# Kernel optimization log

Hardware: AMD Instinct MI355X
Metric: run time of the kernel (lower is better)

Reference implementation:

```python
"""Hybrid diffusion / flow-matching backbone: 4 layers of a parallel-branch trunk.

Each layer: adaLN-modulated RMSNorm -> ONE combined input projection whose columns are
partitioned into (a) differential-attention heads (2-D axial rotary on latent tokens) and
(b) chunked spatial-gating MLP groups (gMLP style, 128-position chunks, bidirectional),
plus two per-channel sigmoid branch gates. Each branch is projected to D_MODEL, the branches
are merged by the sigmoid gates, then one output projection; gated residual add.
Then adaLN-modulated RMSNorm -> SwiGLU FFN -> gated residual add.
Context tokens are an un-noised prefix through the same weights, modulated by c_ctx,
reading only context; latent queries attend to all latent keys plus all context keys
in one softmax per map.

Inputs: x (BATCH, SEQ, D_MODEL), c (BATCH, D_MODEL), ctx (BATCH, CTX_LEN, D_MODEL),
c_ctx (D_MODEL,), per-layer parameters stacked on a leading DEPTH axis.
Output: (BATCH, SEQ, D_MODEL) latent stream after the final RMSNorm.
"""
import math
import jax, jax.numpy as jnp
from jax import lax

D_MODEL = 1024
BATCH = 16
SEQ = 2048
DEPTH = 4

CTX_LEN = 256
GRID_W = 64
ATTN_HEADS = 4
QK_DIM = 64
V_DIM = 2 * QK_DIM
ATTN_WIDTH = ATTN_HEADS * V_DIM
QK_WIDTH = ATTN_HEADS * 2 * QK_DIM
CHUNK = 128
SG_GROUPS = 4
SG_GROUP_DIM = 128
SG_WIDTH = SG_GROUPS * SG_GROUP_DIM
D_FF = ((8 * D_MODEL // 3 + 255) // 256) * 256
Q_BLOCK = 128
ROPE_THETA = 10000.0
EPS = 1e-6

K_OFF = 0
V_OFF = K_OFF + QK_WIDTH
Q_OFF = V_OFF + ATTN_WIDTH
U_OFF = Q_OFF + QK_WIDTH
SGV_OFF = U_OFF + SG_WIDTH
GATE_OFF = SGV_OFF + SG_WIDTH
IN_WIDTH = GATE_OFF + 2 * D_MODEL


def rms_norm(x, g):
    xf = x.astype(jnp.float32)
    y = xf * lax.rsqrt(jnp.mean(xf * xf, axis=-1, keepdims=True) + EPS)
    return (y * g.astype(jnp.float32)).astype(x.dtype)


def layer_norm(x, g):
    xf = x.astype(jnp.float32)
    mu = jnp.mean(xf, axis=-1, keepdims=True)
    var = jnp.mean(jnp.square(xf - mu), axis=-1, keepdims=True)
    return ((xf - mu) * lax.rsqrt(var + EPS) * g.astype(jnp.float32)).astype(x.dtype)


def modulate(h, shift, scale):
    return h * (1 + scale) + shift


def axial_rope_tables(n_tokens, dtype):
    rows = n_tokens // GRID_W
    row = jnp.broadcast_to(jnp.arange(rows)[:, None], (rows, GRID_W)).reshape(-1).astype(jnp.float32)
    col = jnp.broadcast_to(jnp.arange(GRID_W)[None, :], (rows, GRID_W)).reshape(-1).astype(jnp.float32)
    half = QK_DIM // 2
    inv = 1.0 / (ROPE_THETA ** (jnp.arange(0, half, 2, dtype=jnp.float32) / half))
    ang_r = row[:, None] * inv[None, :]
    ang_c = col[:, None] * inv[None, :]
    return (jnp.cos(ang_r).astype(dtype), jnp.sin(ang_r).astype(dtype),
            jnp.cos(ang_c).astype(dtype), jnp.sin(ang_c).astype(dtype))


def rotate(x, cos, sin):
    x1, x2 = jnp.split(x, 2, axis=-1)
    return jnp.concatenate([x1 * cos - x2 * sin, x2 * cos + x1 * sin], axis=-1)


def apply_rope2d(x, tables):
    cr, sr, cc, sc = [t[None, :, None, None, :] for t in tables]
    half = QK_DIM // 2
    return jnp.concatenate([rotate(x[..., :half], cr, sr), rotate(x[..., half:], cc, sc)], axis=-1)


def diff_softmax_attend(q, k, v, lam):
    s = jnp.einsum('bqhmd,bkhmd->bhmqk', q, k).astype(jnp.float32) * (QK_DIM ** -0.5)
    p = jax.nn.softmax(s, axis=-1)
    p = p[:, :, 0] - lam * p[:, :, 1]
    return jnp.einsum('bhqk,bkhd->bqhd', p.astype(v.dtype), v)


def latent_diff_attention(q, k_all, v_all, lam):
    B, S = q.shape[0], q.shape[1]
    nb = S // Q_BLOCK
    qb = q.reshape(B, nb, Q_BLOCK, ATTN_HEADS, 2, QK_DIM).swapaxes(0, 1)
    out = lax.map(lambda blk: diff_softmax_attend(blk, k_all, v_all, lam), qb)
    return out.swapaxes(0, 1).reshape(B, S, ATTN_HEADS, V_DIM)


def diff_head_out(o, subln_g, lam_init):
    B, T = o.shape[0], o.shape[1]
    return (rms_norm(o, subln_g) * (1.0 - lam_init)).reshape(B, T, ATTN_WIDTH)


def spatial_gating(u, v, norm_g, w_s, b_s):
    B, T = v.shape[0], v.shape[1]
    vc = layer_norm(v, norm_g).reshape(B, T // CHUNK, CHUNK, SG_GROUPS, SG_GROUP_DIM)
    mixed = jnp.einsum('gpq,bnqgd->bnpgd', w_s, vc) + b_s.T[None, None, :, :, None]
    return u * mixed.reshape(B, T, SG_WIDTH)


def merge_branches(attn, sg, gates, w_a, w_sg, w_o):
    ga, gb = jnp.split(jax.nn.sigmoid(gates), 2, axis=-1)
    return (ga * (attn @ w_a) + gb * (sg @ w_sg)) @ w_o


def swiglu(h, w_in, w_out):
    a, b = jnp.split(h @ w_in, 2, axis=-1)
    return (jax.nn.silu(a) * b) @ w_out


def qk_heads(p):
    return p.reshape(p.shape[0], p.shape[1], ATTN_HEADS, 2, QK_DIM)


def v_heads(p):
    return p.reshape(p.shape[0], p.shape[1], ATTN_HEADS, V_DIM)


def setup_inputs(seed: int = 0) -> dict:
    key = jax.random.key(seed)
    ks = jax.random.split(key, 24)
    f32 = jnp.float32
    nrm = lambda k, shape, s: jax.random.normal(k, shape, f32) * s
    return {
        'x': nrm(ks[0], (BATCH, SEQ, D_MODEL), 1.0),
        'c': nrm(ks[1], (BATCH, D_MODEL), 1.0),
        'ctx': nrm(ks[2], (BATCH, CTX_LEN, D_MODEL), 1.0),
        'c_ctx': nrm(ks[3], (D_MODEL,), 1.0),
        'ada_w': nrm(ks[4], (DEPTH, D_MODEL, 6 * D_MODEL), 0.5 * D_MODEL ** -0.5),
        'ada_b': nrm(ks[5], (DEPTH, 6 * D_MODEL), 0.02),
        'norm1_g': 1.0 + nrm(ks[6], (DEPTH, D_MODEL), 0.02),
        'w_in': nrm(ks[7], (DEPTH, D_MODEL, IN_WIDTH), D_MODEL ** -0.5),
        'lambda_q1': nrm(ks[8], (DEPTH, QK_DIM), 0.1),
        'lambda_k1': nrm(ks[9], (DEPTH, QK_DIM), 0.1),
        'lambda_q2': nrm(ks[10], (DEPTH, QK_DIM), 0.1),
        'lambda_k2': nrm(ks[11], (DEPTH, QK_DIM), 0.1),
        'subln_g': 1.0 + nrm(ks[12], (DEPTH, V_DIM), 0.02),
        'sg_norm_g': 1.0 + nrm(ks[13], (DEPTH, SG_WIDTH), 0.02),
        'sg_w': nrm(ks[14], (DEPTH, SG_GROUPS, CHUNK, CHUNK), CHUNK ** -0.5),
        'sg_b': 1.0 + nrm(ks[15], (DEPTH, SG_GROUPS, CHUNK), 0.01),
        'w_branch_attn': nrm(ks[16], (DEPTH, ATTN_WIDTH, D_MODEL), ATTN_WIDTH ** -0.5),
        'w_branch_sg': nrm(ks[17], (DEPTH, SG_WIDTH, D_MODEL), SG_WIDTH ** -0.5),
        'w_out': nrm(ks[18], (DEPTH, D_MODEL, D_MODEL), D_MODEL ** -0.5),
        'norm2_g': 1.0 + nrm(ks[19], (DEPTH, D_MODEL), 0.02),
        'w_ffn_in': nrm(ks[20], (DEPTH, D_MODEL, 2 * D_FF), D_MODEL ** -0.5),
        'w_ffn_out': nrm(ks[21], (DEPTH, D_FF, D_MODEL), D_FF ** -0.5),
        'final_g': 1.0 + nrm(ks[22], (D_MODEL,), 0.02),
    }


def reference(x, c, ctx, c_ctx, ada_w, ada_b, norm1_g, w_in, lambda_q1, lambda_k1,
              lambda_q2, lambda_k2, subln_g, sg_norm_g, sg_w, sg_b, w_branch_attn,
              w_branch_sg, w_out, norm2_g, w_ffn_in, w_ffn_out, final_g):
    S = x.shape[1]
    tables = axial_rope_tables(S, x.dtype)
    silu_c = jax.nn.silu(c)
    silu_cc = jax.nn.silu(c_ctx)
    x_l, x_c = x, ctx
    for i in range(DEPTH):
        last = i == DEPTH - 1
        mod_l = (silu_c @ ada_w[i] + ada_b[i])[:, None, :]
        mod_c = silu_cc @ ada_w[i] + ada_b[i]
        sh1_l, sc1_l, g1_l, sh2_l, sc2_l, g2_l = jnp.split(mod_l, 6, axis=-1)
        sh1_c, sc1_c, g1_c, sh2_c, sc2_c, g2_c = jnp.split(mod_c, 6, axis=-1)
        lam_init = 0.8 - 0.6 * math.exp(-0.3 * i)
        lam = (jnp.exp(jnp.sum(lambda_q1[i].astype(jnp.float32) * lambda_k1[i].astype(jnp.float32)))
               - jnp.exp(jnp.sum(lambda_q2[i].astype(jnp.float32) * lambda_k2[i].astype(jnp.float32)))
               + lam_init)

        h_l = modulate(rms_norm(x_l, norm1_g[i]), sh1_l, sc1_l)
        h_c = modulate(rms_norm(x_c, norm1_g[i]), sh1_c, sc1_c)
        p_l = h_l @ w_in[i]
        p_c = h_c @ (w_in[i][:, :Q_OFF] if last else w_in[i])

        k_c = qk_heads(p_c[..., K_OFF:V_OFF])
        v_c = v_heads(p_c[..., V_OFF:Q_OFF])
        k_l = apply_rope2d(qk_heads(p_l[..., K_OFF:V_OFF]), tables)
        v_l = v_heads(p_l[..., V_OFF:Q_OFF])
        q_l = apply_rope2d(qk_heads(p_l[..., Q_OFF:U_OFF]), tables)
        k_all = jnp.concatenate([k_c, k_l], axis=1)
        v_all = jnp.concatenate([v_c, v_l], axis=1)

        attn_l = diff_head_out(latent_diff_attention(q_l, k_all, v_all, lam), subln_g[i], lam_init)
        sg_l = spatial_gating(jax.nn.gelu(p_l[..., U_OFF:SGV_OFF]), jax.nn.gelu(p_l[..., SGV_OFF:GATE_OFF]),
                              sg_norm_g[i], sg_w[i], sg_b[i])
        mix_l = merge_branches(attn_l, sg_l, p_l[..., GATE_OFF:], w_branch_attn[i], w_branch_sg[i], w_out[i])
        x_l = x_l + g1_l * mix_l

        if not last:
            q_c = qk_heads(p_c[..., Q_OFF:U_OFF])
            attn_c = diff_head_out(diff_softmax_attend(q_c, k_c, v_c, lam), subln_g[i], lam_init)
            sg_c = spatial_gating(jax.nn.gelu(p_c[..., U_OFF:SGV_OFF]), jax.nn.gelu(p_c[..., SGV_OFF:GATE_OFF]),
                                  sg_norm_g[i], sg_w[i], sg_b[i])
            mix_c = merge_branches(attn_c, sg_c, p_c[..., GATE_OFF:], w_branch_attn[i], w_branch_sg[i], w_out[i])
            x_c = x_c + g1_c * mix_c

        f_l = swiglu(modulate(rms_norm(x_l, norm2_g[i]), sh2_l, sc2_l), w_ffn_in[i], w_ffn_out[i])
        x_l = x_l + g2_l * f_l
        if not last:
            f_c = swiglu(modulate(rms_norm(x_c, norm2_g[i]), sh2_c, sc2_c), w_ffn_in[i], w_ffn_out[i])
            x_c = x_c + g2_c * f_c

    return rms_norm(x_l, final_g)
```

## Files before the change

kernel.hip:

```cpp
#include <hip/hip_runtime.h>
#include <hip/hip_cooperative_groups.h>
#include <cstdio>
#include <cstdint>
#include <cmath>
namespace cg = cooperative_groups;
#ifndef COOP
#define COOP 1
#endif
namespace pg8 {
#define PG8_LAS __attribute__((address_space(3)))
typedef unsigned short bf16_t;
typedef short bf16x8 __attribute__((ext_vector_type(8)));
typedef float f32x4 __attribute__((ext_vector_type(4)));
typedef unsigned u32x4 __attribute__((ext_vector_type(4)));
constexpr int BM = 256, BK = 64, HALF = 128, HTB = HALF * BK * 2  , STAGE_BYTES = 8 * HTB, NXCD = 8, WGM = 8;

__host__ __device__ __forceinline__ int lds_byte(int r, int c) { const int st = (r >> 4) * 2 + (c >> 5), rr = r & 15, cc = c & 31, ob = rr * 64 + cc * 2; return st * 1024 + (ob ^ (((ob >> 9) & 1) << 5)); }
__host__ __device__ __forceinline__ void stage_rc(int b, int& R, int& C) { const int st = b / 1024, sb = b % 1024, swz = sb ^ (((sb >> 9) & 1) << 5); R = (st >> 1) * 16 + swz / 64; C = (st & 1) * 32 + (swz % 64) / 2; }
__host__ __device__ __forceinline__ int perm32(int rho) { const int n = rho >> 4, i = rho & 15; return 8 * (i >> 2) + 4 * n + (i & 3); }

struct Unit { int pm, pn; };
struct Gemm { const bf16_t* A; const bf16_t* Bt; int M, N, K; };

struct StaticOrder {
    int nM, nN, nwg, G, c;
    __host__ __device__ void init(int M, int N, int G_, int c_) { nM = M / BM; nN = N / BM; nwg = nM * nN; G = G_; c = c_; }
    __host__ __device__ bool next(int i, Unit& u) const {
        const long L = (long)i * G + c; if (L >= nwg) return false;
        int wgid = (int)L; { const int q = nwg / NXCD, r = nwg % NXCD, xcd = wgid % NXCD, off = wgid / NXCD; wgid = (xcd < r ? xcd * (q + 1) : r * (q + 1) + (xcd - r) * q) + off; }
        const int nig = WGM * nN, gid = wgid / nig, fm = gid * WGM, gsz = (nM - fm) < WGM ? (nM - fm) : WGM;
// ... 120 lines not shown
#undef PG8_LDB
#undef PG8_MMA
#undef PG8_WAIT_V
#undef PG8_WAIT_L
#undef PG8_BAR
#undef PG8_SCHED
}
}

#define LAS __attribute__((address_space(3)))
using pg8::bf16_t; using pg8::bf16x8; using pg8::f32x4; using pg8::u32x4; using pg8::Unit;
typedef float f32x16 __attribute__((ext_vector_type(16)));
typedef unsigned u32x2 __attribute__((ext_vector_type(2)));
constexpr int DM = 1024, NB = 16, SEQ = 2048, CTXL = 256, DEPTH = 4;
constexpr int RL = NB * SEQ, RC = NB * CTXL, RT = RL + RC;
constexpr int INW = 4608, DFF = 2816, NKEYS = CTXL + SEQ;
constexpr float QSCALE = 0.125f * 1.4426950408889634f;
constexpr float EPS = 1e-6f;
constexpr size_t MiB = (size_t)1 << 20;
constexpr size_t WS_ROPE = 65536, WS_LAM = 131072, WS_MOD = 1 * MiB, WS_SGW = 3 * MiB;
constexpr size_t WS_WIN = 4 * MiB, WS_WA = 13 * MiB, WS_WSG = 14 * MiB, WS_WO = 15 * MiB, WS_WF1 = 17 * MiB, WS_WF2 = 28 * MiB;
constexpr size_t WS_XC = 34 * MiB, WS_H = 50 * MiB;
constexpr size_t WS_K = 122 * MiB, WS_VT = 158 * MiB, WS_Q = 194 * MiB, WS_U = 230 * MiB, WS_SV = 266 * MiB, WS_G = 302 * MiB, WS_ACT = 122 * MiB;
constexpr size_t WS_END = 446 * MiB;
constexpr int LDS_BYTES = 147456;
constexpr int NPHASE = 2 + 8 * DEPTH;

struct Params { const float* in[23]; float* out; unsigned char* ws; float lam_init[4]; int lo, hi; };

__device__ __forceinline__ float bf2f(unsigned short b) { return __uint_as_float((unsigned)b << 16); }
__device__ __forceinline__ float bflo(unsigned w) { return __uint_as_float(w << 16); }
__device__ __forceinline__ float bfhi(unsigned w) { return __uint_as_float(w & 0xffff0000u); }
__device__ __forceinline__ unsigned pk2(float lo, float hi) { return pg8::cvt_pk_bf16(lo, hi); }
__device__ __forceinline__ float fast_exp2(float x) { return __builtin_amdgcn_exp2f(x); }
__device__ __forceinline__ float fast_rcp(float x) { return __builtin_amdgcn_rcpf(x); }
__device__ __forceinline__ float sigmoidf_(float x) { return fast_rcp(1.0f + fast_exp2(-1.4426950408889634f * x)); }
__device__ __forceinline__ float siluf_(float x) { return x * sigmoidf_(x); }
__device__ __forceinline__ float geluf_(float x) { const float u = x * (0.7978845608028654f + 0.035677408136300125f * x * x); return x * fast_rcp(1.0f + fast_exp2(-2.8853900817779268f * u)); }
__device__ __forceinline__ float wave_sum(float v) {
#pragma unroll
    for (int o = 1; o < 64; o <<= 1) v += __shfl_xor(v, o);
    return v;
}
#define LDS_WAIT() asm volatile("s_waitcnt lgkmcnt(0)" ::: "memory")

struct EpiG1 {
    static constexpr bool PERM = true, AFTER_DRAIN = false;
// ... 202 lines not shown
            double a = (double)angf; const double twopi = 6.283185307179586476925286766559; a -= twopi * rint(a / twopi);
            double sn = 0.0, cs = 0.0, term = 1.0;
            for (int n = 0; n < 30; n += 2) { cs += ((n & 2) ? -term : term); term *= a / (double)(n + 1); sn += ((n & 2) ? -term : term); term *= a / (double)(n + 2); }
            rope[pos * 32 + m] = (float)cs; rope[pos * 32 + 16 + m] = (float)sn; }
    }
    if (blockIdx.x == 1 && wid < 4) {
        const float a = p.in[8][wid * 64 + lane] * p.in[9][wid * 64 + lane], b = p.in[10][wid * 64 + lane] * p.in[11][wid * 64 + lane];
        const float sa = wave_sum(a), sb = wave_sum(b);
        if (lane == 0) ((float*)(p.ws + WS_LAM))[wid] = expf(sa) - expf(sb) + ((const LAS float*)(lds + 143360 + 200))[wid];
    }
    { bf16_t* sgw = (bf16_t*)(p.ws + WS_SGW); const float* src = p.in[14];
      for (int i = blockIdx.x * 512 + tid; i < 4 * 4 * 128 * 128 / 2; i += gridDim.x * 512) ((unsigned*)sgw)[i] = pk2(src[2 * i], src[2 * i + 1]); }
}

struct AttnArgs { const bf16_t* Q; const bf16_t* K; const bf16_t* VT; bf16_t* O; const float* subln; float lam, oscale; };
constexpr int AKB = 64 * 272, AVB = 128 * 144;
__device__ __forceinline__ void attn_unit(LAS unsigned char* lds, const AttnArgs& a, int b, int h, int qrow0, int ntiles, int tid, int wid, int lane) {
    const int qb = wid >> 1, mp = wid & 1, r32 = lane & 31, hi = lane >> 5;
    const int kch = tid & 15, krow = tid >> 4, vch = tid & 7, vrow = tid >> 3;
    const bf16_t* kctx = a.K + (size_t)(RL + b * CTXL + krow) * 512 + h * 128 + kch * 8;
    const bf16_t* klat = a.K + (size_t)(b * SEQ + krow) * 512 + h * 128 + kch * 8;
    const bf16_t* vsrc = a.VT + ((size_t)((b * 4 + h) * 128 + vrow)) * NKEYS + vch * 8;
    u32x4 kr0, kr1, vr0, vr1;
#define ATT_LOAD(j) do { const bf16_t* kp_ = ((j) < 4) ? kctx + (size_t)(64 * (j)) * 512 : klat + (size_t)(64 * ((j) - 4)) * 512; \
        kr0 = *(const u32x4*)kp_; kr1 = *(const u32x4*)(kp_ + 32 * 512); vr0 = *(const u32x4*)(vsrc + 64 * (j)); vr1 = *(const u32x4*)(vsrc + (size_t)64 * NKEYS + 64 * (j)); } while (0)
#define ATT_STORE(buf) do { *(LAS u32x4*)(lds + (buf) * AKB + krow * 272 + kch * 16) = kr0; *(LAS u32x4*)(lds + (buf) * AKB + (krow + 32) * 272 + kch * 16) = kr1; \
        *(LAS u32x4*)(lds + 2 * AKB + (buf) * AVB + vrow * 144 + vch * 16) = vr0; *(LAS u32x4*)(lds + 2 * AKB + (buf) * AVB + (vrow + 64) * 144 + vch * 16) = vr1; } while (0)
    ATT_LOAD(0);
    bf16x8 qf[4];
    { const bf16_t* qp = a.Q + (size_t)(qrow0 + qb * 32 + r32) * 512 + h * 128 + mp * 64 + hi * 8;
#pragma unroll
      for (int ks = 0; ks < 4; ++ks) qf[ks] = *(const bf16x8*)(qp + ks * 16); }
    ATT_STORE(0);
    __syncthreads();
    f32x16 o[4];
#pragma unroll
    for (int d = 0; d < 4; ++d)
#pragma unroll
        for (int r = 0; r < 16; ++r) o[d][r] = 0.f;
    float mrun = -1e30f, lsum = 0.f;
    for (int j = 0; j < ntiles; ++j) {
        const int cur = j & 1;
        if (j + 1 < ntiles) ATT_LOAD(j + 1);
        f32x16 s0, s1;
#pragma unroll
        for (int r = 0; r < 16; ++r) { s0[r] = 0.f; s1[r] = 0.f; }
        const LAS unsigned char* Kp = lds + cur * AKB + r32 * 272 + (mp * 64 + hi * 8) * 2;
#pragma unroll
        for (int ks = 0; ks < 4; ++ks) {
            const bf16x8 k0 = *(const LAS bf16x8*)(Kp + ks * 32), k1 = *(const LAS bf16x8*)(Kp + 32 * 272 + ks * 32);
            s0 = __builtin_amdgcn_mfma_f32_32x32x16_bf16(k0, qf[ks], s0, 0, 0, 0);
            s1 = __builtin_amdgcn_mfma_f32_32x32x16_bf16(k1, qf[ks], s1, 0, 0, 0);
        }
        float mx = fmaxf(s0[0], s1[0]);
#pragma unroll
        for (int r = 1; r < 16; ++r) mx = fmaxf(mx, fmaxf(s0[r], s1[r]));
        mx = fmaxf(mx, __shfl_xor(mx, 32));
        const float mnew = fmaxf(mrun, mx), alpha = fast_exp2(mrun - mnew); mrun = mnew;
        float ps = 0.f;
#pragma unroll
        for (int r = 0; r < 16; ++r) { s0[r] = fast_exp2(s0[r] - mnew); s1[r] = fast_exp2(s1[r] - mnew); ps += s0[r] + s1[r]; }
        lsum = lsum * alpha + ps;
#pragma unroll
        for (int d = 0; d < 4; ++d)
#pragma unroll
            for (int r = 0; r < 16; ++r) o[d][r] *= alpha;
        bf16x8 pf[4];
        { u32x4 w;
          w.x = pk2(s0[0], s0[1]); w.y = pk2(s0[2], s0[3]); w.z = pk2(s0[4], s0[5]); w.w = pk2(s0[6], s0[7]); pf[0] = __builtin_bit_cast(bf16x8, w);
          w.x = pk2(s0[8], s0[9]); w.y = pk2(s0[10], s0[11]); w.z = pk2(s0[12], s0[13]); w.w = pk2(s0[14], s0[15]); pf[1] = __builtin_bit_cast(bf16x8, w);
          w.x = pk2(s1[0], s1[1]); w.y = pk2(s1[2], s1[3]); w.z = pk2(s1[4], s1[5]); w.w = pk2(s1[6], s1[7]); pf[2] = __builtin_bit_cast(bf16x8, w);
          w.x = pk2(s1[8], s1[9]); w.y = pk2(s1[10], s1[11]); w.z = pk2(s1[12], s1[13]); w.w = pk2(s1[14], s1[15]); pf[3] = __builtin_bit_cast(bf16x8, w); }
        const LAS unsigned char* Vp = lds + 2 * AKB + cur * AVB + r32 * 144 + hi * 16;
#pragma unroll
        for (int d = 0; d < 4; ++d)
#pragma unroll
            for (int s4 = 0; s4 < 4; ++s4) { const bf16x8 vf = *(const LAS bf16x8*)(Vp + d * 32 * 144 + s4 * 32); o[d] = __builtin_amdgcn_mfma_f32_32x32x16_bf16(vf, pf[s4], o[d], 0, 0, 0); }
        if (j + 1 < ntiles) ATT_STORE(cur ^ 1);
        __syncthreads();
    }
#undef ATT_LOAD
#undef ATT_STORE
    const float ltot = lsum + __shfl_xor(lsum, 32), inv = 1.0f / ltot;
    LAS float* X = (LAS float*)lds;
    if (mp == 1) {
#pragma unroll
        for (int d = 0; d < 4; ++d)
#pragma unroll
            for (int r = 0; r < 16; ++r) X[(qb * 64 + d * 16 + r) * 64 + lane] = o[d][r] * inv;
    }
    __syncthreads();
    if (mp == 0) {
        float ss = 0.f;
#pragma unroll
        for (int d = 0; d < 4; ++d)
#pragma unroll
            for (int r = 0; r < 16; ++r) { const float v = o[d][r] * inv - a.lam * X[(qb * 64 + d * 16 + r) * 64 + lane]; o[d][r] = v; ss += v * v; }
        ss += __shfl_xor(ss, 32);
        const float rn = a.oscale / sqrtf(ss * (1.0f / 128.0f) + EPS);
        bf16_t* op = a.O + (size_t)(qrow0 + qb * 32 + r32) * 512 + h * 128 + 4 * hi;
#pragma unroll
        for (int d = 0; d < 4; ++d)
#pragma unroll
            for (int g4 = 0; g4 < 4; ++g4) { const f32x4 gv = *(const f32x4*)(a.subln + d * 32 + 8 * g4 + 4 * hi);
                u32x2 w; w.x = pk2(o[d][4 * g4] * rn * gv.x, o[d][4 * g4 + 1] * rn * gv.y); w.y = pk2(o[d][4 * g4 + 2] * rn * gv.z, o[d][4 * g4 + 3] * rn * gv.w);
// ... 29 lines not shown
      for (int pbi = 0; pbi < 2; ++pbi) { const int pcol = (ph * 2 + pbi) * 32 + r32;
        f32x16 acc[4];
#pragma unroll
        for (int d = 0; d < 4; ++d)
#pragma unroll
            for (int r = 0; r < 16; ++r) acc[d][r] = 0.f;
        const bf16_t* wrow = sgw + ((size_t)g * 128 + pcol) * 128 + hi * 8;
        const LAS unsigned char* ap = lds + (g * 128 + r32) * 272 + hi * 16;
#pragma unroll
        for (int ks = 0; ks < 8; ++ks) { const bf16x8 bf = *(const bf16x8*)(wrow + ks * 16);
#pragma unroll
            for (int d = 0; d < 4; ++d) { const bf16x8 af = *(const LAS bf16x8*)(ap + d * 32 * 272 + ks * 32); acc[d] = __builtin_amdgcn_mfma_f32_32x32x16_bf16(af, bf, acc[d], 0, 0, 0); } }
        const float bias = sgb[g * 128 + pcol];
        bf16_t* up = U + (size_t)(R0 + pcol) * 512 + g * 128 + 4 * hi;
#pragma unroll
        for (int d = 0; d < 4; ++d)
#pragma unroll
            for (int g4 = 0; g4 < 4; ++g4) { const u32x2 uu = *(const u32x2*)(up + d * 32 + 8 * g4);
                u32x2 w; w.x = pk2(bflo(uu.x) * (acc[d][4 * g4] + bias), bfhi(uu.x) * (acc[d][4 * g4 + 1] + bias)); w.y = pk2(bflo(uu.y) * (acc[d][4 * g4 + 2] + bias), bfhi(uu.y) * (acc[d][4 * g4 + 3] + bias));
                *(u32x2*)(up + d * 32 + 8 * g4) = w; } } }
    __syncthreads();
}
__device__ __forceinline__ void mixer_phase(const Params& p, int layer, bool last, LAS unsigned char* lds, int tid, int wid, int lane) {
    AttnArgs a; a.Q = (const bf16_t*)(p.ws + WS_Q); a.K = (const bf16_t*)(p.ws + WS_K); a.VT = (const bf16_t*)(p.ws + WS_VT); a.O = (bf16_t*)(p.ws + WS_Q);
    a.subln = p.in[12] + layer * 128; a.lam = ((const float*)(p.ws + WS_LAM))[layer]; a.oscale = 1.0f - ((const LAS float*)(lds + 143360 + 200))[layer];
    const int n_ctx_att = last ? 0 : 128, n_sg = last ? 256 : 288, n_items = 1024 + n_ctx_att + n_sg, G = gridDim.x;
    for (int it = blockIdx.x; it < n_items; it += G) {
        if (it < 1024) {
            int bh, qblk;
            if (G == 256) { const int c = it & 255, round = it >> 8, x = c & 7, slot = c >> 3; bh = round * 16 + x * 2 + (slot >> 4); qblk = slot & 15; } else { bh = it >> 4; qblk = it & 15; }
            attn_unit(lds, a, bh >> 2, bh & 3, (bh >> 2) * SEQ + qblk * 128, 36, tid, wid, lane);
        } else if (it < 1024 + n_ctx_att) { const int r = it - 1024, bh = r >> 1, half = r & 1;
            attn_unit(lds, a, bh >> 2, bh & 3, RL + (bh >> 2) * CTXL + half * 128, 4, tid, wid, lane);
        } else { const int n = it - 1024 - n_ctx_att;
            sg_unit(lds, n * 128, (const bf16_t*)(p.ws + WS_SV), (bf16_t*)(p.ws + WS_U), p.in[13] + layer * 512, (const bf16_t*)(p.ws + WS_SGW) + (size_t)layer * 4 * 128 * 128, p.in[15] + layer * 512, tid, wid, lane);
        }
    }
}
__device__ __forceinline__ void final_phase(const Params& p, int wid, int lane) {
    const float* g = p.in[22]; const int gw = blockIdx.x * 8 + wid, NGW = gridDim.x * 8;
    for (int r = gw; r < RL; r += NGW) { float* xr = p.out + (size_t)r * DM;
        f32x4 v[4]; float ss = 0.f;
#pragma unroll
        for (int j = 0; j < 4; ++j) { v[j] = ((const f32x4*)xr)[lane + 64 * j]; ss += (v[j].x * v[j].x + v[j].y * v[j].y) + (v[j].z * v[j].z + v[j].w * v[j].w); }
        const float rstd = 1.0f / sqrtf(wave_sum(ss) * (1.0f / DM) + EPS);
#pragma unroll
        for (int j = 0; j < 4; ++j) ((f32x4*)xr)[lane + 64 * j] = (v[j] * rstd) * ((const f32x4*)g)[lane + 64 * j]; }
}

constexpr int LDSP_OFF = 143360;
__device__ __forceinline__ unsigned long long ldsp64(LAS const unsigned* P, int i) {
    const unsigned lo = __builtin_amdgcn_readfirstlane(P[2 * i]), hi = __builtin_amdgcn_readfirstlane(P[2 * i + 1]); return ((unsigned long long)hi << 32) | lo; }
__device__ __forceinline__ Params load_params(LAS unsigned char* lds) {
    LAS const unsigned* P = (LAS const unsigned*)(lds + LDSP_OFF);
    Params q;
    q.in[0] = (const float*)(const __attribute__((address_space(1))) float*)ldsp64(P, 0);
    q.in[1] = (const float*)(const __attribute__((address_space(1))) float*)ldsp64(P, 1);
    q.in[2] = (const float*)(const __attribute__((address_space(1))) float*)ldsp64(P, 2);
    q.in[3] = (const float*)(const __attribute__((address_space(1))) float*)ldsp64(P, 3);
    q.in[4] = (const float*)(const __attribute__((address_space(1))) float*)ldsp64(P, 4);
    q.in[5] = (const float*)(const __attribute__((address_space(1))) float*)ldsp64(P, 5);
    q.in[6] = (const float*)(const __attribute__((address_space(1))) float*)ldsp64(P, 6);
    q.in[7] = (const float*)(const __attribute__((address_space(1))) float*)ldsp64(P, 7);
    q.in[8] = (const float*)(const __attribute__((address_space(1))) float*)ldsp64(P, 8);
    q.in[9] = (const float*)(const __attribute__((address_space(1))) float*)ldsp64(P, 9);
    q.in[10] = (const float*)(const __attribute__((address_space(1))) float*)ldsp64(P, 10);
    q.in[11] = (const float*)(const __attribute__((address_space(1))) float*)ldsp64(P, 11);
    q.in[12] = (const float*)(const __attribute__((address_space(1))) float*)ldsp64(P, 12);
    q.in[13] = (const float*)(const __attribute__((address_space(1))) float*)ldsp64(P, 13);
    q.in[14] = (const float*)(const __attribute__((address_space(1))) float*)ldsp64(P, 14);
// ... 23 lines not shown
        P[2] = (unsigned long long)kp.in[2];
        P[3] = (unsigned long long)kp.in[3];
        P[4] = (unsigned long long)kp.in[4];
        P[5] = (unsigned long long)kp.in[5];
        P[6] = (unsigned long long)kp.in[6];
        P[7] = (unsigned long long)kp.in[7];
        P[8] = (unsigned long long)kp.in[8];
        P[9] = (unsigned long long)kp.in[9];
        P[10] = (unsigned long long)kp.in[10];
        P[11] = (unsigned long long)kp.in[11];
        P[12] = (unsigned long long)kp.in[12];
        P[13] = (unsigned long long)kp.in[13];
        P[14] = (unsigned long long)kp.in[14];
        P[15] = (unsigned long long)kp.in[15];
        P[16] = (unsigned long long)kp.in[16];
        P[17] = (unsigned long long)kp.in[17];
        P[18] = (unsigned long long)kp.in[18];
        P[19] = (unsigned long long)kp.in[19];
        P[20] = (unsigned long long)kp.in[20];
        P[21] = (unsigned long long)kp.in[21];
        P[22] = (unsigned long long)kp.in[22];
        P[23] = (unsigned long long)kp.out; P[24] = (unsigned long long)kp.ws;
        LAS float* Pf = (LAS float*)(lds + LDSP_OFF + 200);
        Pf[0] = kp.lam_init[0]; Pf[1] = kp.lam_init[1]; Pf[2] = kp.lam_init[2]; Pf[3] = kp.lam_init[3]; }
    __syncthreads();
#define FRESH() int tid = threadIdx.x; asm volatile("" : "+v"(tid)); const int lane = tid & 63, wid = __builtin_amdgcn_readfirstlane(tid >> 6); (void)lane; (void)wid; (void)tid; const Params p = load_params(lds); unsigned char* ws = p.ws; (void)ws
    int ph = 0;
#ifndef PHM
#define PHM 0xffff
#endif
#define RUNS(k) ((k) >= lo && (k) < hi)
#define SEAM() do { if (RUNS(ph) && RUNS(ph + 1)) { cg::this_grid().sync(); } ++ph; } while (0)
    if ((PHM & 1) && RUNS(ph)) { FRESH(); prologue_phase(p, lds, tid, wid, lane); __syncthreads(); convert_layer_weights(p, 0, lds, wid, lane); }
    SEAM();
    for (int layer = 0; layer < DEPTH; ++layer) {
        const bool last = layer == DEPTH - 1;
        const int M = last ? RL : RT;
        if ((PHM & 2) && RUNS(ph)) { FRESH(); if (layer > 0) convert_layer_weights(p, layer, lds, wid, lane); norm_phase(p, layer, 0, RT, wid, lane); }
        SEAM();
        if ((PHM & 4) && RUNS(ph)) { FRESH();
            EpiG1 E{(bf16_t*)(ws + WS_K), (bf16_t*)(ws + WS_VT), (bf16_t*)(ws + WS_Q), (bf16_t*)(ws + WS_U), (bf16_t*)(ws + WS_SV), (bf16_t*)(ws + WS_G), (const float*)(ws + WS_ROPE), 0};
            pg8::Gemm g{(const bf16_t*)(ws + WS_H), (const bf16_t*)(ws + WS_WIN), M, INW, DM}; pg8::StaticOrder S; S.init(M, INW, G, (int)blockIdx.x);
            pg8::gemm_phase<EpiG1, pg8::StaticOrder, true, true>(lds, g, S, E);
            if (last) {
                EpiG1 E2 = E; E2.row_off = RL;
                pg8::Gemm g2{(const bf16_t*)(ws + WS_H) + (size_t)RL * DM, (const bf16_t*)(ws + WS_WIN), RC, 1024, DM}; pg8::StaticOrder S2; S2.init(RC, 1024, G, (int)blockIdx.x);
                pg8::gemm_phase<EpiG1, pg8::StaticOrder, true, true>(lds, g2, S2, E2);
            }
        }
        SEAM();
        if ((PHM & 8) && RUNS(ph)) { FRESH(); mixer_phase(p, layer, last, lds, tid, wid, lane); }
        SEAM();
        if ((PHM & 16) && RUNS(ph)) { FRESH();
            pg8::StaticOrder S; S.init(M, DM, G, (int)blockIdx.x);
            { EpiMerge<1> E{(const bf16_t*)(ws + WS_G), (bf16_t*)(ws + WS_H)}; pg8::Gemm g{(const bf16_t*)(ws + WS_Q), (const bf16_t*)(ws + WS_WA), M, DM, 512};
              pg8::gemm_phase<EpiMerge<1>, pg8::StaticOrder, true, true>(lds, g, S, E); }
            { EpiMerge<2> E{(const bf16_t*)(ws + WS_G), (bf16_t*)(ws + WS_H)}; pg8::Gemm g{(const bf16_t*)(ws + WS_U), (const bf16_t*)(ws + WS_WSG), M, DM, 512};
              pg8::gemm_phase<EpiMerge<2>, pg8::StaticOrder, true, true>(lds, g, S, E); }
        }
        SEAM();
        if ((PHM & 32) && RUNS(ph)) { FRESH();
            const float* modl = (const float*)(ws + WS_MOD) + (size_t)layer * 17 * 6144;
            const float* xl_in = layer == 0 ? p.in[0] : p.out; const float* xc_in = layer == 0 ? p.in[2] : (const float*)(ws + WS_XC);
            EpiResid E{xl_in, xc_in, p.out, (float*)(ws + WS_XC), modl + 2 * DM};
            pg8::Gemm g{(const bf16_t*)(ws + WS_H), (const bf16_t*)(ws + WS_WO), M, DM, DM}; pg8::StaticOrder S; S.init(M, DM, G, (int)blockIdx.x);
            pg8::gemm_phase<EpiResid, pg8::StaticOrder, true, true>(lds, g, S, E);
        }
        SEAM();
        if ((PHM & 64) && RUNS(ph)) { FRESH(); norm_phase(p, layer, 1, M, wid, lane); }
        SEAM();
        if ((PHM & 128) && RUNS(ph)) { FRESH();
            EpiFfn1 E{(bf16_t*)(ws + WS_ACT)};
            pg8::Gemm g{(const bf16_t*)(ws + WS_H), (const bf16_t*)(ws + WS_WF1), M, 2 * DFF, DM}; pg8::StaticOrder S; S.init(M, 2 * DFF, G, (int)blockIdx.x);
            pg8::gemm_phase<EpiFfn1, pg8::StaticOrder, true, true>(lds, g, S, E);
        }
        SEAM();
        if ((PHM & 256) && RUNS(ph)) { FRESH();
            const float* modl = (const float*)(ws + WS_MOD) + (size_t)layer * 17 * 6144;
            EpiResid E{p.out, (const float*)(ws + WS_XC), p.out, (float*)(ws + WS_XC), modl + 5 * DM};
            pg8::Gemm g{(const bf16_t*)(ws + WS_ACT), (const bf16_t*)(ws + WS_WF2), M, DM, DFF}; pg8::StaticOrder S; S.init(M, DM, G, (int)blockIdx.x);
            pg8::gemm_phase<EpiResid, pg8::StaticOrder, true, true>(lds, g, S, E);
        }
        SEAM();
    }
    if ((PHM & 512) && RUNS(ph)) { FRESH(); final_phase(p, wid, lane); }
#undef RUNS
#undef SEAM
}

extern "C" void kernel_launch(void* const* d_in, const int* in_sizes, int n_in, void* d_out, int out_size, void* d_ws, size_t ws_size, hipStream_t stream) {
    static int grid = 0;
    if (grid == 0) {
        if (n_in != 23 || out_size != RL * DM || ws_size < WS_END) { fprintf(stderr, "kernel_launch: unexpected shapes (n_in %d out %d ws %zu)\n", n_in, out_size, ws_size); grid = -1; return; }
        int dev = 0, cus = 0, per_cu = 0;
        hipGetDevice(&dev); hipDeviceGetAttribute(&cus, hipDeviceAttributeMultiprocessorCount, dev);
        if (hipFuncSetAttribute((const void*)fwd_kernel, hipFuncAttributeMaxDynamicSharedMemorySize, LDS_BYTES) != hipSuccess) { fprintf(stderr, "kernel_launch: hipFuncSetAttribute failed\n"); grid = -1; return; }
        if (hipOccupancyMaxActiveBlocksPerMultiprocessor(&per_cu, (const void*)fwd_kernel, 512, LDS_BYTES) != hipSuccess || per_cu < 1) { fprintf(stderr, "kernel_launch: occupancy query says %d\n", per_cu); per_cu = 1; }
        (void)hipGetLastError();
        grid = cus * per_cu;
        if (grid > 256) grid = 256;
    }
    if (grid < 0) return;
    Params p{};
    for (int i = 0; i < 23; ++i) p.in[i] = (const float*)d_in[i];
    p.out = (float*)d_out; p.ws = (unsigned char*)d_ws;
    for (int i = 0; i < 4; ++i) p.lam_init[i] = (float)(0.8 - 0.6 * std::exp(-0.3 * (double)i));
#if COOP
    p.lo = 0; p.hi = NPHASE;
    void* args[] = {&p};
    hipError_t e = hipLaunchCooperativeKernel((const void*)fwd_kernel, dim3(grid), dim3(512), args, LDS_BYTES, stream);
    if (e != hipSuccess) fprintf(stderr, "cooperative launch failed: %s (grid %d)\n", hipGetErrorString(e), grid);
#else
    for (int k = 0; k < NPHASE; ++k) { p.lo = k; p.hi = k + 1; hipLaunchKernelGGL(fwd_kernel, dim3(grid), dim3(512), LDS_BYTES, stream, p); }
#endif
}
```

Before: 7.859 ms.

## Replace grid syncs with hierarchical XCD barrier and software-pipeline attention loop

Swaps the cooperative-groups grid sync between phases for a custom two-level barrier: blocks first sync within their XCD through atomic counters, then one representative per XCD syncs globally. The barrier words are cleared by a memset before launch. The attention inner loop is restructured so that the PV MFMAs of the previous tile overlap with the exp of the current tile. A lazy-rescale scheme only updates the running max when the new max exceeds a threshold, and interleaving is guided by sched_group_barrier. It also adds DUP_GEMM/DUP_ATTN probe switches, off by default, and risks barrier correctness or timeout fallbacks.

```diff
diff --git a/kernel.hip b/kernel.hip
--- a/kernel.hip
+++ b/kernel.hip
@@ -6,6 +6,12 @@
 namespace cg = cooperative_groups;
 #ifndef COOP
 #define COOP 1
+#endif
+#ifndef DUP_GEMM
+#define DUP_GEMM 0
+#endif
+#ifndef DUP_ATTN
+#define DUP_ATTN 0
 #endif
 namespace pg8 {
 #define PG8_LAS __attribute__((address_space(3)))
@@ -172,7 +178,8 @@
 constexpr size_t WS_WIN = 4 * MiB, WS_WA = 13 * MiB, WS_WSG = 14 * MiB, WS_WO = 15 * MiB, WS_WF1 = 17 * MiB, WS_WF2 = 28 * MiB;
 constexpr size_t WS_XC = 34 * MiB, WS_H = 50 * MiB;
 constexpr size_t WS_K = 122 * MiB, WS_VT = 158 * MiB, WS_Q = 194 * MiB, WS_U = 230 * MiB, WS_SV = 266 * MiB, WS_G = 302 * MiB, WS_ACT = 122 * MiB;
-constexpr size_t WS_END = 446 * MiB;
+constexpr size_t WS_O = DUP_ATTN ? 446 * MiB : WS_Q;
+constexpr size_t WS_END = (DUP_ATTN ? 482 : 446) * MiB;
 constexpr int LDS_BYTES = 147456;
 constexpr int NPHASE = 2 + 8 * DEPTH;
 
@@ -421,65 +428,97 @@
     const bf16_t* klat = a.K + (size_t)(b * SEQ + krow) * 512 + h * 128 + kch * 8;
     const bf16_t* vsrc = a.VT + ((size_t)((b * 4 + h) * 128 + vrow)) * NKEYS + vch * 8;
     u32x4 kr0, kr1, vr0, vr1;
-#define ATT_LOAD(j) do { const bf16_t* kp_ = ((j) < 4) ? kctx + (size_t)(64 * (j)) * 512 : klat + (size_t)(64 * ((j) - 4)) * 512; \
-        kr0 = *(const u32x4*)kp_; kr1 = *(const u32x4*)(kp_ + 32 * 512); vr0 = *(const u32x4*)(vsrc + 64 * (j)); vr1 = *(const u32x4*)(vsrc + (size_t)64 * NKEYS + 64 * (j)); } while (0)
-#define ATT_STORE(buf) do { *(LAS u32x4*)(lds + (buf) * AKB + krow * 272 + kch * 16) = kr0; *(LAS u32x4*)(lds + (buf) * AKB + (krow + 32) * 272 + kch * 16) = kr1; \
-        *(LAS u32x4*)(lds + 2 * AKB + (buf) * AVB + vrow * 144 + vch * 16) = vr0; *(LAS u32x4*)(lds + 2 * AKB + (buf) * AVB + (vrow + 64) * 144 + vch * 16) = vr1; } while (0)
-    ATT_LOAD(0);
+#define ATT_LOADK(j) do { const bf16_t* kp_ = ((j) < 4) ? kctx + (size_t)(64 * (j)) * 512 : klat + (size_t)(64 * ((j) - 4)) * 512; kr0 = *(const u32x4*)kp_; kr1 = *(const u32x4*)(kp_ + 32 * 512); } while (0)
+#define ATT_LOADV(j) do { vr0 = *(const u32x4*)(vsrc + 64 * (j)); vr1 = *(const u32x4*)(vsrc + (size_t)64 * NKEYS + 64 * (j)); } while (0)
+#define ATT_STOREK(j) do { *(LAS u32x4*)(lds + ((j) & 1) * AKB + krow * 272 + kch * 16) = kr0; *(LAS u32x4*)(lds + ((j) & 1) * AKB + (krow + 32) * 272 + kch * 16) = kr1; } while (0)
+#define ATT_STOREV(j) do { *(LAS u32x4*)(lds + 2 * AKB + ((j) & 1) * AVB + vrow * 144 + vch * 16) = vr0; *(LAS u32x4*)(lds + 2 * AKB + ((j) & 1) * AVB + (vrow + 64) * 144 + vch * 16) = vr1; } while (0)
     bf16x8 qf[4];
     { const bf16_t* qp = a.Q + (size_t)(qrow0 + qb * 32 + r32) * 512 + h * 128 + mp * 64 + hi * 8;
 #pragma unroll
       for (int ks = 0; ks < 4; ++ks) qf[ks] = *(const bf16x8*)(qp + ks * 16); }
-    ATT_STORE(0);
+    ATT_LOADK(0); ATT_STOREK(0);
     __syncthreads();
     f32x16 o[4];
 #pragma unroll
     for (int d = 0; d < 4; ++d)
 #pragma unroll
         for (int r = 0; r < 16; ++r) o[d][r] = 0.f;
-    float mrun = -1e30f, lsum = 0.f;
-    for (int j = 0; j < ntiles; ++j) {
-        const int cur = j & 1;
-        if (j + 1 < ntiles) ATT_LOAD(j + 1);
-        f32x16 s0, s1;
-#pragma unroll
-        for (int r = 0; r < 16; ++r) { s0[r] = 0.f; s1[r] = 0.f; }
-        const LAS unsigned char* Kp = lds + cur * AKB + r32 * 272 + (mp * 64 + hi * 8) * 2;
-#pragma unroll
-        for (int ks = 0; ks < 4; ++ks) {
-            const bf16x8 k0 = *(const LAS bf16x8*)(Kp + ks * 32), k1 = *(const LAS bf16x8*)(Kp + 32 * 272 + ks * 32);
-            s0 = __builtin_amdgcn_mfma_f32_32x32x16_bf16(k0, qf[ks], s0, 0, 0, 0);
-            s1 = __builtin_amdgcn_mfma_f32_32x32x16_bf16(k1, qf[ks], s1, 0, 0, 0);
-        }
-        float mx = fmaxf(s0[0], s1[0]);
-#pragma unroll
-        for (int r = 1; r < 16; ++r) mx = fmaxf(mx, fmaxf(s0[r], s1[r]));
-        mx = fmaxf(mx, __shfl_xor(mx, 32));
-        const float mnew = fmaxf(mrun, mx), alpha = fast_exp2(mrun - mnew); mrun = mnew;
-        float ps = 0.f;
-#pragma unroll
-        for (int r = 0; r < 16; ++r) { s0[r] = fast_exp2(s0[r] - mnew); s1[r] = fast_exp2(s1[r] - mnew); ps += s0[r] + s1[r]; }
-        lsum = lsum * alpha + ps;
-#pragma unroll
-        for (int d = 0; d < 4; ++d)
-#pragma unroll
-            for (int r = 0; r < 16; ++r) o[d][r] *= alpha;
-        bf16x8 pf[4];
-        { u32x4 w;
-          w.x = pk2(s0[0], s0[1]); w.y = pk2(s0[2], s0[3]); w.z = pk2(s0[4], s0[5]); w.w = pk2(s0[6], s0[7]); pf[0] = __builtin_bit_cast(bf16x8, w);
-          w.x = pk2(s0[8], s0[9]); w.y = pk2(s0[10], s0[11]); w.z = pk2(s0[12], s0[13]); w.w = pk2(s0[14], s0[15]); pf[1] = __builtin_bit_cast(bf16x8, w);
-          w.x = pk2(s1[0], s1[1]); w.y = pk2(s1[2], s1[3]); w.z = pk2(s1[4], s1[5]); w.w = pk2(s1[6], s1[7]); pf[2] = __builtin_bit_cast(bf16x8, w);
-          w.x = pk2(s1[8], s1[9]); w.y = pk2(s1[10], s1[11]); w.z = pk2(s1[12], s1[13]); w.w = pk2(s1[14], s1[15]); pf[3] = __builtin_bit_cast(bf16x8, w); }
-        const LAS unsigned char* Vp = lds + 2 * AKB + cur * AVB + r32 * 144 + hi * 16;
-#pragma unroll
-        for (int d = 0; d < 4; ++d)
-#pragma unroll
-            for (int s4 = 0; s4 < 4; ++s4) { const bf16x8 vf = *(const LAS bf16x8*)(Vp + d * 32 * 144 + s4 * 32); o[d] = __builtin_amdgcn_mfma_f32_32x32x16_bf16(vf, pf[s4], o[d], 0, 0, 0); }
-        if (j + 1 < ntiles) ATT_STORE(cur ^ 1);
+    float mref = 0.f, lsum = 0.f, alpha_pend = 1.f; bool pend = false; f32x16 negm, s0, s1; bf16x8 pf[4];
+#pragma unroll
+    for (int r = 0; r < 16; ++r) negm[r] = 0.f;
+    constexpr float THR = 8.0f;
+#define ATT_QK(t) do { const LAS unsigned char* Kp = lds + ((t) & 1) * AKB + r32 * 272 + (mp * 64 + hi * 8) * 2; \
+        _Pragma("unroll") for (int ks = 0; ks < 4; ++ks) { \
+            const bf16x8 k0 = *(const LAS bf16x8*)(Kp + ks * 32), k1 = *(const LAS bf16x8*)(Kp + 32 * 272 + ks * 32); \
+            if (ks == 0) { s0 = __builtin_amdgcn_mfma_f32_32x32x16_bf16(k0, qf[0], negm, 0, 0, 0); s1 = __builtin_amdgcn_mfma_f32_32x32x16_bf16(k1, qf[0], negm, 0, 0, 0); } \
+            else { s0 = __builtin_amdgcn_mfma_f32_32x32x16_bf16(k0, qf[ks], s0, 0, 0, 0); s1 = __builtin_amdgcn_mfma_f32_32x32x16_bf16(k1, qf[ks], s1, 0, 0, 0); } } } while (0)
+#define ATT_CHECK(first) do { float mx = __builtin_fmaxf(__builtin_fmaxf(s0[0], s1[0]), s0[1]); \
+        _Pragma("unroll") for (int r = 2; r < 16; r += 2) mx = __builtin_fmaxf(__builtin_fmaxf(mx, s0[r]), s0[r + 1]); \
+        _Pragma("unroll") for (int r = 1; r < 16; r += 2) mx = __builtin_fmaxf(__builtin_fmaxf(mx, s1[r]), s1[(r + 1) & 15]); \
+        pend = false; \
+        if ((first) || __any(mx > THR)) { mx = fmaxf(mx, __shfl_xor(mx, 32)); \
+            const float delta = (first) ? mx : fmaxf(mx, 0.f); alpha_pend = fast_exp2(-delta); mref += delta; lsum *= alpha_pend; pend = !(first); \
+            _Pragma("unroll") for (int r = 0; r < 16; ++r) { negm[r] = -mref; s0[r] -= delta; s1[r] -= delta; } } } while (0)
+#define ATT_EXPSUM() do { float ps = 0.f; _Pragma("unroll") for (int r = 0; r < 16; ++r) { s0[r] = fast_exp2(s0[r]); s1[r] = fast_exp2(s1[r]); ps += s0[r] + s1[r]; } lsum += ps; } while (0)
+#define ATT_PACK() do { u32x4 w; \
+        w.x = pk2(s0[0], s0[1]); w.y = pk2(s0[2], s0[3]); w.z = pk2(s0[4], s0[5]); w.w = pk2(s0[6], s0[7]); pf[0] = __builtin_bit_cast(bf16x8, w); \
+        w.x = pk2(s0[8], s0[9]); w.y = pk2(s0[10], s0[11]); w.z = pk2(s0[12], s0[13]); w.w = pk2(s0[14], s0[15]); pf[1] = __builtin_bit_cast(bf16x8, w); \
+        w.x = pk2(s1[0], s1[1]); w.y = pk2(s1[2], s1[3]); w.z = pk2(s1[4], s1[5]); w.w = pk2(s1[6], s1[7]); pf[2] = __builtin_bit_cast(bf16x8, w); \
+        w.x = pk2(s1[8], s1[9]); w.y = pk2(s1[10], s1[11]); w.z = pk2(s1[12], s1[13]); w.w = pk2(s1[14], s1[15]); pf[3] = __builtin_bit_cast(bf16x8, w); } while (0)
+#define ATT_PV(t) do { const LAS unsigned char* Vp = lds + 2 * AKB + ((t) & 1) * AVB + r32 * 144 + hi * 16; \
+        _Pragma("unroll") for (int s4 = 0; s4 < 4; ++s4) _Pragma("unroll") for (int d = 0; d < 4; ++d) { \
+            const bf16x8 vf = *(const LAS bf16x8*)(Vp + d * 32 * 144 + s4 * 32); o[d] = __builtin_amdgcn_mfma_f32_32x32x16_bf16(vf, pf[s4], o[d], 0, 0, 0); } } while (0)
+#define ATT_RESC() do { if (pend) { _Pragma("unroll") for (int d = 0; d < 4; ++d) _Pragma("unroll") for (int r = 0; r < 16; ++r) o[d][r] *= alpha_pend; } } while (0)
+    ATT_LOADK(1); ATT_LOADV(0);
+    ATT_QK(0); ATT_CHECK(true); ATT_EXPSUM(); ATT_PACK();
+    ATT_STOREK(1); ATT_STOREV(0);
+    __syncthreads();
+    for (int t = 1; t < ntiles; ++t) {
+        if (t + 1 < ntiles) ATT_LOADK(t + 1);
+        ATT_LOADV(t);
+        ATT_QK(t);
+        ATT_CHECK(false);
+        __builtin_amdgcn_sched_barrier(0);
+        { bf16x8 pfo[4] = {pf[0], pf[1], pf[2], pf[3]};
+          const LAS unsigned char* Vp = lds + 2 * AKB + ((t - 1) & 1) * AVB + r32 * 144 + hi * 16;
+          float ps = 0.f;
+#pragma unroll
+          for (int s4 = 0; s4 < 4; ++s4) {
+#pragma unroll
+              for (int d = 0; d < 4; ++d) { const bf16x8 vf = *(const LAS bf16x8*)(Vp + d * 32 * 144 + s4 * 32); o[d] = __builtin_amdgcn_mfma_f32_32x32x16_bf16(vf, pfo[s4], o[d], 0, 0, 0); }
+              if (s4 < 2) {
+#pragma unroll
+                  for (int r = 8 * s4; r < 8 * s4 + 8; ++r) { s0[r] = fast_exp2(s0[r]); ps += s0[r]; }
+              } else {
+#pragma unroll
+                  for (int r = 8 * (s4 - 2); r < 8 * (s4 - 2) + 8; ++r) { s1[r] = fast_exp2(s1[r]); ps += s1[r]; }
+              }
+          }
+          lsum += ps;
+          asm volatile("" : "+v"(s0), "+v"(s1), "+v"(lsum));
+          __builtin_amdgcn_sched_group_barrier(0x100, 2, 0);
+#pragma unroll
+          for (int i = 0; i < 16; ++i) { __builtin_amdgcn_sched_group_barrier(0x008, 1, 0); __builtin_amdgcn_sched_group_barrier(0x100, 1, 0); __builtin_amdgcn_sched_group_barrier(0x002, 4, 0); }
+        }
+        __builtin_amdgcn_sched_barrier(0);
+        ATT_RESC();
+        ATT_PACK();
+        if (t + 1 < ntiles) ATT_STOREK(t + 1);
+        ATT_STOREV(t);
         __syncthreads();
     }
-#undef ATT_LOAD
-#undef ATT_STORE
+    ATT_PV(ntiles - 1);
+    __syncthreads();
+#undef ATT_QK
+#undef ATT_CHECK
+#undef ATT_EXPSUM
+#undef ATT_PACK
+#undef ATT_PV
+#undef ATT_RESC
+#undef ATT_LOADK
+#undef ATT_LOADV
+#undef ATT_STOREK
+#undef ATT_STOREV
     const float ltot = lsum + __shfl_xor(lsum, 32), inv = 1.0f / ltot;
     LAS float* X = (LAS float*)lds;
     if (mp == 1) {
@@ -555,10 +594,11 @@
     __syncthreads();
 }
 __device__ __forceinline__ void mixer_phase(const Params& p, int layer, bool last, LAS unsigned char* lds, int tid, int wid, int lane) {
-    AttnArgs a; a.Q = (const bf16_t*)(p.ws + WS_Q); a.K = (const bf16_t*)(p.ws + WS_K); a.VT = (const bf16_t*)(p.ws + WS_VT); a.O = (bf16_t*)(p.ws + WS_Q);
+    AttnArgs a; a.Q = (const bf16_t*)(p.ws + WS_Q); a.K = (const bf16_t*)(p.ws + WS_K); a.VT = (const bf16_t*)(p.ws + WS_VT); a.O = (bf16_t*)(p.ws + WS_O);
     a.subln = p.in[12] + layer * 128; a.lam = ((const float*)(p.ws + WS_LAM))[layer]; a.oscale = 1.0f - ((const LAS float*)(lds + 143360 + 200))[layer];
     const int n_ctx_att = last ? 0 : 128, n_sg = last ? 256 : 288, n_items = 1024 + n_ctx_att + n_sg, G = gridDim.x;
-    for (int it = blockIdx.x; it < n_items; it += G) {
+    for (int rep = 0; rep < (DUP_ATTN ? 2 : 1); ++rep)
+    for (int it = blockIdx.x; it < (rep == 0 ? n_items : 1024); it += G) {
         if (it < 1024) {
             int bh, qblk;
             if (G == 256) { const int c = it & 255, round = it >> 8, x = c & 7, slot = c >> 3; bh = round * 16 + x * 2 + (slot >> 4); qblk = slot & 15; } else { bh = it >> 4; qblk = it & 15; }
@@ -579,6 +619,75 @@
         const float rstd = 1.0f / sqrtf(wave_sum(ss) * (1.0f / DM) + EPS);
 #pragma unroll
         for (int j = 0; j < 4; ++j) ((f32x4*)xr)[lane + 64 * j] = (v[j] * rstd) * ((const f32x4*)g)[lane + 64 * j]; }
+}
+
+typedef unsigned gu32_unused_t;
+#define RLX_AGENT __ATOMIC_RELAXED, __HIP_MEMORY_SCOPE_AGENT
+#define XB_TMO      128
+#define XB_XCNT(j)  (256  + 64 * (j))
+#define XB_XSUB(j)  (1280 + 64 * (j))
+#define XB_XGEN(j)  (2304 + 64 * (j))
+#define XB_TOP      3328
+#define XB_TOPGEN   3392
+#define XCD_BAR_WORDS 3456
+#define XB_SPIN_CAP (1u << 18)
+
+__device__ __forceinline__ unsigned xb_ld(unsigned* p)              { return __hip_atomic_load(p, __ATOMIC_RELAXED, __HIP_MEMORY_SCOPE_AGENT); }
+__device__ __forceinline__ unsigned xb_add(unsigned* p, unsigned v) { return __hip_atomic_fetch_add(p, v, __ATOMIC_RELAXED, __HIP_MEMORY_SCOPE_AGENT); }
+__device__ __forceinline__ unsigned xb_xcc_id() { return (unsigned)__builtin_amdgcn_s_getreg((3 << 11) | 20) & 0xFu; }
+#define XB_SPIN(cond, bar) do { unsigned _sp = 0; while (cond) { __builtin_amdgcn_s_sleep(1); \
+    if ((++_sp & 255u) == 0u) { if (xb_ld(&(bar)[XB_TMO])) break; if (_sp > XB_SPIN_CAP) { atomicAdd(&(bar)[XB_TMO], 1u); break; } } } } while (0)
+struct XcdBarrier {
+    unsigned* bar; unsigned x;
+    volatile LAS unsigned* st;
+};
+
+__device__ __forceinline__ XcdBarrier xcd_barrier_post(unsigned* bar, volatile LAS unsigned* st) {
+    XcdBarrier b; b.bar = bar; b.x = xb_xcc_id(); b.st = st;
+    if (threadIdx.x == 0) (void)xb_add(&bar[XB_XCNT(b.x)], 1u);
+    return b;
+}
+__device__ __forceinline__ void xcd_barrier_complete(unsigned* bar, unsigned x, unsigned& nloc, unsigned& nx) {
+    const unsigned G = gridDim.x * gridDim.y * gridDim.z;
+    unsigned sum, cnt, mine, sp = 0u;
+    for (;;) {
+        sum = 0u; cnt = 0u; mine = 0u;
+#pragma unroll
+        for (unsigned j = 0; j < 16; ++j) { const unsigned c = xb_ld(&bar[XB_XCNT(j)]); sum += c; cnt += (c > 0u) ? 1u : 0u; mine = (j == x) ? c : mine; }
+        if (sum == G) break;
+        __builtin_amdgcn_s_sleep(1);
+        if ((++sp & 255u) == 0u) { if (xb_ld(&bar[XB_TMO])) break; if (sp > XB_SPIN_CAP) { atomicAdd(&bar[XB_TMO], 1u); break; } }
+    }
+    nloc = mine > 0u ? mine : 1u; nx = cnt > 0u ? cnt : 1u;
+}
+
+__device__ __forceinline__ void xcd_barrier(const XcdBarrier& b) {
+    asm volatile("s_waitcnt vmcnt(0)" ::: "memory");
+    __syncthreads();
+    if (threadIdx.x == 0) {
+        unsigned* bar = b.bar;
+        __builtin_amdgcn_s_waitcnt(0);
+        unsigned nloc = b.st[0], nx = b.st[1];
+        if (nloc == 0u) { xcd_barrier_complete(bar, b.x, nloc, nx); b.st[0] = nloc; b.st[1] = nx; }
+        const unsigned old = xb_add(&bar[XB_XSUB(b.x)], 1u);
+        const unsigned gen = old / nloc;
+        if (old + 1u == (gen + 1u) * nloc) {
+            __builtin_amdgcn_fence(__ATOMIC_RELEASE, "agent");
+            asm volatile("s_waitcnt vmcnt(0)" ::: "memory");
+            const unsigned og = xb_add(&bar[XB_TOP], 1u);
+            const unsigned tg = og / nx;
+            if (og + 1u == (tg + 1u) * nx) xb_add(&bar[XB_TOPGEN], 1u);
+            else XB_SPIN(xb_ld(&bar[XB_TOPGEN]) == tg, bar);
+            __builtin_amdgcn_fence(__ATOMIC_ACQUIRE, "agent");
+            xb_add(&bar[XB_XGEN(b.x)], 1u);
+            asm volatile("s_waitcnt vmcnt(0)" ::: "memory");
+        } else {
+            XB_SPIN(xb_ld(&bar[XB_XGEN(b.x)]) == gen, bar);
+            __builtin_amdgcn_fence(__ATOMIC_ACQUIRE, "agent");
+            asm volatile("s_waitcnt vmcnt(0)" ::: "memory");
+        }
+    }
+    __syncthreads();
 }
 
 constexpr int LDSP_OFF = 143360;
@@ -648,7 +757,10 @@
         P[22] = (unsigned long long)kp.in[22];
         P[23] = (unsigned long long)kp.out; P[24] = (unsigned long long)kp.ws;
         LAS float* Pf = (LAS float*)(lds + LDSP_OFF + 200);
-        Pf[0] = kp.lam_init[0]; Pf[1] = kp.lam_init[1]; Pf[2] = kp.lam_init[2]; Pf[3] = kp.lam_init[3]; }
+        Pf[0] = kp.lam_init[0]; Pf[1] = kp.lam_init[1]; Pf[2] = kp.lam_init[2]; Pf[3] = kp.lam_init[3];
+        volatile LAS unsigned* st = (volatile LAS unsigned*)(lds + LDSP_OFF + 256); st[0] = 0u; st[1] = 0u; }
+    __syncthreads();
+    if (hi - lo > 2) { const XcdBarrier b0 = xcd_barrier_post((unsigned*)kp.ws, (volatile LAS unsigned*)(lds + LDSP_OFF + 256)); if (threadIdx.x == 0) ((volatile LAS unsigned*)(lds + LDSP_OFF + 256))[2] = b0.x; }
     __syncthreads();
 #define FRESH() int tid = threadIdx.x; asm volatile("" : "+v"(tid)); const int lane = tid & 63, wid = __builtin_amdgcn_readfirstlane(tid >> 6); (void)lane; (void)wid; (void)tid; const Params p = load_params(lds); unsigned char* ws = p.ws; (void)ws
     int ph = 0;
@@ -656,7 +768,8 @@
 #define PHM 0xffff
 #endif
 #define RUNS(k) ((k) >= lo && (k) < hi)
-#define SEAM() do { if (RUNS(ph) && RUNS(ph + 1)) { cg::this_grid().sync(); } ++ph; } while (0)
+#define SEAM() do { if (RUNS(ph) && RUNS(ph + 1)) { if (ph == 0) cg::this_grid().sync(); else { XcdBarrier xb_; xb_.bar = (unsigned*)(__attribute__((address_space(1))) unsigned*)ldsp64((LAS const unsigned*)(lds + LDSP_OFF), 24); \
+        xb_.x = ((volatile LAS unsigned*)(lds + LDSP_OFF + 256))[2]; xb_.st = (volatile LAS unsigned*)(lds + LDSP_OFF + 256); xcd_barrier(xb_); } } ++ph; } while (0)
     if ((PHM & 1) && RUNS(ph)) { FRESH(); prologue_phase(p, lds, tid, wid, lane); __syncthreads(); convert_layer_weights(p, 0, lds, wid, lane); }
     SEAM();
     for (int layer = 0; layer < DEPTH; ++layer) {
@@ -664,7 +777,7 @@
         const int M = last ? RL : RT;
         if ((PHM & 2) && RUNS(ph)) { FRESH(); if (layer > 0) convert_layer_weights(p, layer, lds, wid, lane); norm_phase(p, layer, 0, RT, wid, lane); }
         SEAM();
-        if ((PHM & 4) && RUNS(ph)) { FRESH();
+        if ((PHM & 4) && RUNS(ph)) for (int rep = 0; rep < (DUP_GEMM ? 2 : 1); ++rep) { FRESH();
             EpiG1 E{(bf16_t*)(ws + WS_K), (bf16_t*)(ws + WS_VT), (bf16_t*)(ws + WS_Q), (bf16_t*)(ws + WS_U), (bf16_t*)(ws + WS_SV), (bf16_t*)(ws + WS_G), (const float*)(ws + WS_ROPE), 0};
             pg8::Gemm g{(const bf16_t*)(ws + WS_H), (const bf16_t*)(ws + WS_WIN), M, INW, DM}; pg8::StaticOrder S; S.init(M, INW, G, (int)blockIdx.x);
             pg8::gemm_phase<EpiG1, pg8::StaticOrder, true, true>(lds, g, S, E);
@@ -677,9 +790,9 @@
         SEAM();
         if ((PHM & 8) && RUNS(ph)) { FRESH(); mixer_phase(p, layer, last, lds, tid, wid, lane); }
         SEAM();
-        if ((PHM & 16) && RUNS(ph)) { FRESH();
+        if ((PHM & 16) && RUNS(ph)) for (int rep = 0; rep < (DUP_GEMM ? 2 : 1); ++rep) { FRESH();
             pg8::StaticOrder S; S.init(M, DM, G, (int)blockIdx.x);
-            { EpiMerge<1> E{(const bf16_t*)(ws + WS_G), (bf16_t*)(ws + WS_H)}; pg8::Gemm g{(const bf16_t*)(ws + WS_Q), (const bf16_t*)(ws + WS_WA), M, DM, 512};
+            { EpiMerge<1> E{(const bf16_t*)(ws + WS_G), (bf16_t*)(ws + WS_H)}; pg8::Gemm g{(const bf16_t*)(ws + WS_O), (const bf16_t*)(ws + WS_WA), M, DM, 512};
               pg8::gemm_phase<EpiMerge<1>, pg8::StaticOrder, true, true>(lds, g, S, E); }
             { EpiMerge<2> E{(const bf16_t*)(ws + WS_G), (bf16_t*)(ws + WS_H)}; pg8::Gemm g{(const bf16_t*)(ws + WS_U), (const bf16_t*)(ws + WS_WSG), M, DM, 512};
               pg8::gemm_phase<EpiMerge<2>, pg8::StaticOrder, true, true>(lds, g, S, E); }
@@ -695,7 +808,7 @@
         SEAM();
         if ((PHM & 64) && RUNS(ph)) { FRESH(); norm_phase(p, layer, 1, M, wid, lane); }
         SEAM();
-        if ((PHM & 128) && RUNS(ph)) { FRESH();
+        if ((PHM & 128) && RUNS(ph)) for (int rep = 0; rep < (DUP_GEMM ? 2 : 1); ++rep) { FRESH();
             EpiFfn1 E{(bf16_t*)(ws + WS_ACT)};
             pg8::Gemm g{(const bf16_t*)(ws + WS_H), (const bf16_t*)(ws + WS_WF1), M, 2 * DFF, DM}; pg8::StaticOrder S; S.init(M, 2 * DFF, G, (int)blockIdx.x);
             pg8::gemm_phase<EpiFfn1, pg8::StaticOrder, true, true>(lds, g, S, E);
@@ -732,6 +845,7 @@
     p.out = (float*)d_out; p.ws = (unsigned char*)d_ws;
     for (int i = 0; i < 4; ++i) p.lam_init[i] = (float)(0.8 - 0.6 * std::exp(-0.3 * (double)i));
 #if COOP
+    if (hipMemsetAsync(d_ws, 0, 16384, stream) != hipSuccess) { fprintf(stderr, "kernel_launch: memset of barrier words failed\n"); return; }
     p.lo = 0; p.hi = NPHASE;
     void* args[] = {&p};
     hipError_t e = hipLaunchCooperativeKernel((const void*)fwd_kernel, dim3(grid), dim3(512), args, LDS_BYTES, stream);
```

After: 7.238 ms. 1.09x faster.
